# Kernel tuning notes

Measured on AMD Instinct MI355X. Metric: run time of the kernel, lower is better.

## Reference

```python
import math
import jax
import jax.numpy as jnp
from jax import lax

D_MODEL = 1024
BATCH = 1
SEQ = 16384
DEPTH = 4
DEC_BATCH = 8
DEC_SEQ = 64
PAST_LEN = 2048

CHUNK = 64
N_MIXERS = 2
N_GDN_LAYERS = (DEPTH + 1) // 2
N_SB_LAYERS = DEPTH // 2
MEM_TOKENS = 256
MEM_HEADS = 4
MEM_HEAD_DIM = 64
MEM_WIDTH = MEM_HEADS * MEM_HEAD_DIM
GDN_HEAD_DIM = 128
GDN_HEADS = 6
GDN_WIDTH = GDN_HEADS * GDN_HEAD_DIM
GDN_CONV = 4
GDN_CONV_CH = 3 * GDN_WIDTH
GDN_TOK_IN = 4 * GDN_WIDTH + 2 * GDN_HEADS
GDN_IN = GDN_TOK_IN + MEM_WIDTH
GDN_MIX = GDN_WIDTH + MEM_WIDTH
SB_HEAD_DIM = 128
SB_HEADS = 4
SB_WIDTH = SB_HEADS * SB_HEAD_DIM
SB_TOK_IN = 3 * SB_WIDTH
SB_IN = SB_TOK_IN + MEM_WIDTH
SB_MIX = SB_WIDTH + MEM_WIDTH
SB_BLOCK = 128
D_FF = 4 * D_MODEL
NORM_EPS = 1e-6


def rms_norm(x, gain):
    xf = x.astype(jnp.float32)
    y = xf * lax.rsqrt(jnp.mean(xf * xf, axis=-1, keepdims=True) + NORM_EPS)
    return (y * gain.astype(jnp.float32)).astype(x.dtype)


def l2_norm(x):
    xf = x.astype(jnp.float32)
    return (xf * lax.rsqrt(jnp.sum(xf * xf, axis=-1, keepdims=True) + NORM_EPS)).astype(x.dtype)


def causal_conv_silu(x, buf, w):
    t = x.shape[1]
    xp = jnp.concatenate([buf.astype(x.dtype), x], axis=1)
    y = xp[:, 0:t] * w[0]
    for j in range(1, GDN_CONV):
        y = y + xp[:, j:j + t] * w[j]
    return jax.nn.silu(y), xp[:, -(GDN_CONV - 1):]


def gdn_chunked(q, k, v, beta, g, s0, chunk):
    f32 = jnp.float32
    b, t, h, dk = q.shape
    dv = v.shape[-1]
    n = t // chunk

    def blocks(a):
        a = a.astype(f32).reshape((b, n, chunk, h) + a.shape[3:])
        return jnp.swapaxes(jnp.moveaxis(a, 2, 3), 0, 1)

    qc, kc, vc = blocks(q), blocks(k), blocks(v)
    bc = blocks(beta)
    gc = jnp.cumsum(blocks(g), axis=-1)
    idx = jnp.arange(chunk)
    causal = idx[:, None] >= idx[None, :]
    strict = idx[:, None] > idx[None, :]
    diff = gc[..., :, None] - gc[..., None, :]
    decay = jnp.where(causal, jnp.exp(jnp.where(causal, diff, 0.0)), 0.0)
    kb = kc * bc[..., None]
    lower = jnp.einsum('nbhid,nbhjd->nbhij', kb, kc) * jnp.where(strict, decay, 0.0)
    lhs = lower + jnp.eye(chunk, dtype=f32)
    rhs = jnp.concatenate([vc * bc[..., None], kb * jnp.exp(gc)[..., None]], axis=-1)
    sol = lax.linalg.triangular_solve(lhs, rhs, left_side=True, lower=True, unit_diagonal=True)
    u, w = sol[..., :dv], sol[..., dv:]
    a_intra = jnp.einsum('nbhid,nbhjd->nbhij', qc, kc) * decay
    q_dec = qc * jnp.exp(gc)[..., None]
    k_dec = kc * jnp.exp(gc[..., -1:] - gc)[..., None]
    g_last = jnp.exp(gc[..., -1])[..., None, None]

    def step(s, inp):
        u_c, w_c, a_c, qd_c, kd_c, gl_c = inp
        v_new = u_c - jnp.einsum('bhck,bhkv->bhcv', w_c, s)
        o_c = jnp.einsum('bhck,bhkv->bhcv', qd_c, s) + jnp.einsum('bhij,bhjv->bhiv', a_c, v_new)
        s = s * gl_c + jnp.einsum('bhck,bhcv->bhkv', kd_c, v_new)
        return s, o_c

    s_fin, o = lax.scan(step, s0.astype(f32), (u, w, a_intra, q_dec, k_dec, g_last))
    o = jnp.moveaxis(jnp.swapaxes(o, 0, 1), 2, 3).reshape(b, t, h, dv)
    return o, s_fin


def gdn_mixer(tok, conv_buf, s0, conv_w, a_log, dt_bias, o_gain):
    b, t, _ = tok.shape
    tw = GDN_WIDTH
    qkv_raw = tok[..., :3 * tw]
    z = tok[..., 3 * tw:4 * tw]
    b_raw = tok[..., 4 * tw:4 * tw + GDN_HEADS]
    a_raw = tok[..., 4 * tw + GDN_HEADS:]
    qkv, new_buf = causal_conv_silu(qkv_raw, conv_buf, conv_w)
    q, k, v = (u.reshape(b, t, GDN_HEADS, GDN_HEAD_DIM) for u in jnp.split(qkv, 3, axis=-1))
    q = l2_norm(q) * (GDN_HEAD_DIM ** -0.5)
    k = l2_norm(k)
    beta = jax.nn.sigmoid(b_raw.astype(jnp.float32))
    g = -jnp.exp(a_log.astype(jnp.float32)) * jax.nn.softplus(a_raw.astype(jnp.float32) + dt_bias.astype(jnp.float32))
    o, s_new = gdn_chunked(q, k, v, beta, g, s0, min(CHUNK, t))
    o = rms_norm(o.astype(tok.dtype), o_gain) * jax.nn.silu(z.reshape(b, t, GDN_HEADS, GDN_HEAD_DIM))
    return o.reshape(b, t, tw), new_buf, s_new.astype(tok.dtype)


def sb_qkv(tok, q_gain, k_gain):
    b, t, _ = tok.shape
    q, k, v = (u.reshape(b, t, SB_HEADS, SB_HEAD_DIM) for u in jnp.split(tok, 3, axis=-1))
    return rms_norm(q, q_gain) * (SB_HEAD_DIM ** -0.5), rms_norm(k, k_gain), v


def sb_attend(q, k_dg, v_dg, k_off, v_off):
    f32 = jnp.float32
    qn = q.shape[1]
    idx = jnp.arange(qn)
    strict = idx[:, None] > idx[None, :]
    incl = (idx[:, None] >= idx[None, :]).astype(f32)
    z_d = jnp.einsum('bqhd,bshd->bhqs', q, k_dg).astype(f32)
    m_d = jnp.where(strict, jnp.log1p(jnp.exp(z_d)), 0.0)
    c_d = jnp.einsum('bhqj,js->bhqs', m_d, incl)
    a_d = jnp.where(strict, jnp.exp(z_d - c_d), 0.0)
    out = jnp.einsum('bhqs,bshd->bqhd', a_d.astype(v_dg.dtype), v_dg)
    if k_off is not None:
        nb = k_off.shape[1]
        bi = jnp.arange(SB_BLOCK)
        incl_b = (bi[:, None] >= bi[None, :]).astype(f32)
        ni = jnp.arange(nb)
        later = (ni[:, None] > ni[None, :]).astype(f32)
        z_o = jnp.einsum('bqhd,bnshd->bhqns', q, k_off).astype(f32)
        m_o = jnp.log1p(jnp.exp(z_o))
        c_o = jnp.einsum('bhqnj,js->bhqns', m_o, incl_b)
        suf = jnp.einsum('bhqm,mn->bhqn', c_o[..., 0], later) + c_d[..., 0:1]
        a_o = jnp.exp(z_o - c_o - suf[..., None])
        out = out + jnp.einsum('bhqns,bnshd->bqhd', a_o.astype(v_off.dtype), v_off)
    return out


def sb_prompt(q, k, v):
    b, t, h, d = q.shape
    nb = t // SB_BLOCK
    outs = []
    for i in range(nb):
        lo, hi = i * SB_BLOCK, (i + 1) * SB_BLOCK
        if i == 0:
            k_off, v_off = None, None
        else:
            k_off = k[:, :lo].reshape(b, i, SB_BLOCK, h, d)
            v_off = v[:, :lo].reshape(b, i, SB_BLOCK, h, d)
        outs.append(sb_attend(q[:, lo:hi], k[:, lo:hi], v[:, lo:hi], k_off, v_off))
    return jnp.concatenate(outs, axis=1).reshape(b, t, h * d)


def memory_kv(mem, norm_g, w_kv, k_gain):
    b, m, _ = mem.shape
    kv = rms_norm(mem, norm_g) @ w_kv
    k, v = jnp.split(kv, 2, axis=-1)
    k = rms_norm(k.reshape(b, m, MEM_HEADS, MEM_HEAD_DIM), k_gain)
    return k, v.reshape(b, m, MEM_HEADS, MEM_HEAD_DIM)


def memory_attend(mq, mk, mv, q_gain):
    b, t, _ = mq.shape
    q = rms_norm(mq.reshape(b, t, MEM_HEADS, MEM_HEAD_DIM), q_gain)
    s = jnp.einsum('bthd,bmhd->bhtm', q, mk.astype(q.dtype)).astype(jnp.float32) * (MEM_HEAD_DIM ** -0.5)
    p = jax.nn.softmax(s, axis=-1).astype(q.dtype)
    return jnp.einsum('bhtm,bmhd->bthd', p, mv.astype(q.dtype)).reshape(b, t, MEM_WIDTH)


def sq_relu_mlp(h, w_up, w_down):
    a = jax.nn.relu(h @ w_up)
    return (a * a) @ w_down


def setup_inputs(seed: int = 0) -> dict:
    key = jax.random.key(seed)
    ks = jax.random.split(key, 27)
    f32 = jnp.float32
    nrm = lambda k, shape, s=1.0: s * jax.random.normal(k, shape, f32)
    gain = lambda k, shape: 1.0 + 0.02 * jax.random.normal(k, shape, f32)
    dt = jnp.exp(jax.random.uniform(ks[19], (N_GDN_LAYERS, GDN_HEADS), f32) * (math.log(0.1) - math.log(0.001)) + math.log(0.001))
    return {
        'x_prompt': nrm(ks[0], (BATCH, SEQ, D_MODEL)),
        'x_sample': nrm(ks[1], (DEC_BATCH, DEC_SEQ, D_MODEL)),
        'state_gdn_conv': nrm(ks[2], (N_GDN_LAYERS, DEC_BATCH, GDN_CONV - 1, GDN_CONV_CH)),
        'state_gdn_s': nrm(ks[3], (N_GDN_LAYERS, DEC_BATCH, GDN_HEADS, GDN_HEAD_DIM, GDN_HEAD_DIM), 0.1),
        'cache_sb_k': nrm(ks[4], (N_SB_LAYERS, DEC_BATCH, PAST_LEN, SB_HEADS, SB_HEAD_DIM)),
        'cache_sb_v': nrm(ks[5], (N_SB_LAYERS, DEC_BATCH, PAST_LEN, SB_HEADS, SB_HEAD_DIM)),
        'cache_mem_k': nrm(ks[6], (DEPTH, DEC_BATCH, MEM_TOKENS, MEM_HEADS, MEM_HEAD_DIM)),
        'cache_mem_v': nrm(ks[7], (DEPTH, DEC_BATCH, MEM_TOKENS, MEM_HEADS, MEM_HEAD_DIM)),
        'mem_prompt': nrm(ks[8], (BATCH, MEM_TOKENS, D_MODEL)),
        'norm_mix': gain(ks[9], (DEPTH, D_MODEL)),
        'norm_mem': gain(ks[10], (DEPTH, D_MODEL)),
        'norm_ffn': gain(ks[11], (DEPTH, D_MODEL)),
        'w_in_gdn': nrm(ks[12], (N_GDN_LAYERS, D_MODEL, GDN_IN), D_MODEL ** -0.5),
        'w_in_sb': nrm(ks[13], (N_SB_LAYERS, D_MODEL, SB_IN), D_MODEL ** -0.5),
        'w_mem_kv': nrm(ks[14], (DEPTH, D_MODEL, 2 * MEM_WIDTH), D_MODEL ** -0.5),
        'mem_q_gain': gain(ks[15], (DEPTH, MEM_HEAD_DIM)),
        'mem_k_gain': gain(ks[16], (DEPTH, MEM_HEAD_DIM)),
        'gdn_conv_w': nrm(ks[17], (N_GDN_LAYERS, GDN_CONV, GDN_CONV_CH), GDN_CONV ** -0.5),
        'gdn_a_log': jnp.log(jax.random.uniform(ks[18], (N_GDN_LAYERS, GDN_HEADS), f32, 1.0, 16.0)),
        'gdn_dt_bias': dt + jnp.log(-jnp.expm1(-dt)),
        'gdn_o_gain': gain(ks[20], (N_GDN_LAYERS, GDN_HEAD_DIM)),
        'sb_q_gain': gain(ks[21], (N_SB_LAYERS, SB_HEAD_DIM)),
        'sb_k_gain': gain(ks[22], (N_SB_LAYERS, SB_HEAD_DIM)),
        'w_out_gdn': nrm(ks[23], (N_GDN_LAYERS, GDN_MIX, D_MODEL), GDN_MIX ** -0.5),
        'w_out_sb': nrm(ks[26], (N_SB_LAYERS, SB_MIX, D_MODEL), SB_MIX ** -0.5),
        'w_up': nrm(ks[24], (DEPTH, D_MODEL, D_FF), D_MODEL ** -0.5),
        'w_down': nrm(ks[25], (DEPTH, D_FF, D_MODEL), D_FF ** -0.5),
    }


def reference(x_prompt, x_sample, state_gdn_conv, state_gdn_s, cache_sb_k, cache_sb_v, cache_mem_k, cache_mem_v,
              mem_prompt, norm_mix, norm_mem, norm_ffn, w_in_gdn, w_in_sb, w_mem_kv, mem_q_gain, mem_k_gain,
              gdn_conv_w, gdn_a_log, gdn_dt_bias, gdn_o_gain, sb_q_gain, sb_k_gain, w_out_gdn, w_out_sb, w_up, w_down):
    yp, ys = x_prompt, x_sample
    bp = x_prompt.shape[0]
    bs, t_new = x_sample.shape[0], x_sample.shape[1]
    past = cache_sb_k.shape[2]
    n_past_blk = past // SB_BLOCK
    pc, pst, pk, pv, pmk, pmv = [], [], [], [], [], []
    sc, sst, sk, sv = [], [], [], []
    for i in range(DEPTH):
        j = i // N_MIXERS
        mk, mv = memory_kv(mem_prompt, norm_mem[i], w_mem_kv[i], mem_k_gain[i])
        pmk.append(mk)
        pmv.append(mv)
# ... rest of the reference not shown
```

## Files before the change

### kernel.hip

```cpp
#include <hip/hip_runtime.h>
#include <hip/hip_cooperative_groups.h>
#include <cstdio>
#include <cstdint>
namespace cg = cooperative_groups;

typedef unsigned short bf16_t;
typedef short bf16x8 __attribute__((ext_vector_type(8)));
typedef float f32x16 __attribute__((ext_vector_type(16)));
typedef float f32x4 __attribute__((ext_vector_type(4)));
typedef unsigned u4 __attribute__((ext_vector_type(4)));
typedef unsigned u2 __attribute__((ext_vector_type(2)));
#define DEVI __device__ __forceinline__
__device__ __forceinline__ u4 mk4(unsigned a, unsigned b, unsigned c, unsigned d) { u4 r; r.x = a; r.y = b; r.z = c; r.w = d; return r; }
__device__ __forceinline__ u2 mk2(unsigned a, unsigned b) { u2 r; r.x = a; r.y = b; return r; }
#define MFMA32(a, b, c) __builtin_amdgcn_mfma_f32_32x32x16_bf16((a), (b), (c), 0, 0, 0)
#define LDS_BARRIER() do { asm volatile("s_waitcnt lgkmcnt(0)" ::: "memory"); __builtin_amdgcn_s_barrier(); } while (0)
#define GLOAD16(dst, ptr) asm volatile("global_load_dwordx4 %0, %1, off" : "=&v"(dst) : "v"(ptr) : "memory")
#define VMWAIT(n) asm volatile("s_waitcnt vmcnt(" #n ")" ::: "memory")
#define MFMA16(a, b, c) __builtin_amdgcn_mfma_f32_16x16x32_bf16((a), (b), (c), 0, 0, 0)

constexpr int DM = 1024, TP = 16384, TS = 512, TA = TP + TS, DFF = 4096;
constexpr int NP_GDN = 3456, NP_SB = 1792, MQ_GDN = 3200, MQ_SB = 1536;
constexpr int NCHUNK = 264, NITEM = NCHUNK * 6;
constexpr float EPS = 1e-6f;
// ... 224 lines not shown
template <int D>
DEVI void attn_store(bf16_t* Ks, bf16_t* Vt, const u4 (&kr)[D / 32], const u4 (&vr)[D / 32]) {
  const int tid = get_tid();
#pragma unroll
  for (int i = 0; i < D / 32; ++i) {
    const int c = tid + 256 * i, key = c / (D / 8), dch = c % (D / 8);
    *(u4*)(Ks + key * (D + 8) + dch * 8) = kr[i];
    const int kx = key ^ ((dch & 15) << 2);
    const unsigned w[4] = {vr[i].x, vr[i].y, vr[i].z, vr[i].w};
#pragma unroll
    for (int e = 0; e < 8; ++e) Vt[(dch * 8 + e) * 72 + kx] = (bf16_t)((w[e >> 1] >> (16 * (e & 1))) & 0xffffu);
  }
}

template <int D, int MODE>
DEVI void attn_item(const bf16_t* __restrict__ qsrc, int qpitch, int nq, const float* __restrict__ qgain, float qscale,
                    const KVSrc& segA, int nA, int qposA0, int maskA, const KVSrc& segB, int nB,
                    bf16_t* __restrict__ out, int opitch, unsigned char* smem, float* __restrict__ carry_out = nullptr) {
  constexpr int KPT = D + 8, NKS = D / 16, NDB = D / 32, NCH = D / 32;
  constexpr int STAGE = 64 * KPT + D * 72;
  const int tid = get_tid(), lane = tid & 63, wave = tid >> 6, l31 = lane & 31, lh = lane >> 5;
  bf16_t* sbase = (bf16_t*)smem;
  const bool active = wave * 32 < nq;
  bf16x8 qf[NKS];
  {
    float qv[NKS][8]; float ss = 0.f;
    const bf16_t* qp = qsrc + (size_t)(wave * 32 + l31) * qpitch + lh * 8;
#pragma unroll
    for (int ks = 0; ks < NKS; ++ks) {
      u4 u = mk4(0, 0, 0, 0);
      if (active) u = *(const u4*)(qp + ks * 16);
      const unsigned w[4] = {u.x, u.y, u.z, u.w};
#pragma unroll
      for (int e = 0; e < 4; ++e) { qv[ks][2 * e] = lo2f(w[e]); qv[ks][2 * e + 1] = hi2f(w[e]); }
#pragma unroll
      for (int e = 0; e < 8; ++e) ss += qv[ks][e] * qv[ks][e];
    }
    ss += __shfl_xor(ss, 32);
    const float sc = rsqrtf(ss * (1.f / D) + EPS) * qscale;
#pragma unroll
    for (int ks = 0; ks < NKS; ++ks) {
      const float4 g0 = *(const float4*)(qgain + ks * 16 + lh * 8), g1 = *(const float4*)(qgain + ks * 16 + lh * 8 + 4);
      u4 u;
      u.x = pk2(qv[ks][0] * sc * g0.x, qv[ks][1] * sc * g0.y); u.y = pk2(qv[ks][2] * sc * g0.z, qv[ks][3] * sc * g0.w);
      u.z = pk2(qv[ks][4] * sc * g1.x, qv[ks][5] * sc * g1.y); u.w = pk2(qv[ks][6] * sc * g1.z, qv[ks][7] * sc * g1.w);
      qf[ks] = as_frag(u);
    }
  }
  f32x16 oacc[NDB];
#pragma unroll
  for (int db = 0; db < NDB; ++db)
#pragma unroll
    for (int r = 0; r < 16; ++r) oacc[db][r] = 0.f;
  float carry = 0.f, mx = -1e30f, lsum = 0.f;
  const int ntot = nA + nB;
  const int qpos = qposA0 + wave * 32 + l31;
  u4 kr[NCH], vr[NCH];
  {
    const bool inA = 0 < nA; const int tix = inA ? nA - 1 : nB - 1;
    attn_load<D>(inA ? segA : segB, tix * 64, kr, vr);
    __syncthreads();
    attn_store<D>(sbase, sbase + 64 * KPT, kr, vr);
    __syncthreads();
  }
  for (int it = 0; it < ntot; ++it) {
    const int cur = it & 1;
    if (it + 1 < ntot) {
      const bool nInA = (it + 1) < nA; const int tix = nInA ? nA - 2 - it : nB - 1 - (it + 1 - nA);
      attn_load<D>(nInA ? segA : segB, tix * 64, kr, vr);
    }
    const bool inA = it < nA;
    const int kbase = inA ? (nA - 1 - it) * 64 : 0;
    const bf16_t* Ks = sbase + cur * STAGE;
    const bf16_t* Vt = Ks + 64 * KPT;
    const bool mneed = inA && maskA && (kbase + 63 >= qposA0 + wave * 32);
    const bool skip = !active || (inA && maskA && (kbase > qposA0 + wave * 32 + 31));
    if (!skip) {
      bf16x8 pf[2][2];
      if (MODE == 0) {
        float after = carry;
#pragma unroll
        for (int rt = 1; rt >= 0; --rt) {
          f32x16 z;
#pragma unroll
          for (int r = 0; r < 16; ++r) z[r] = 0.f;
#pragma unroll
          for (int ks = 0; ks < NKS; ++ks) {
            const bf16x8 a = *(const bf16x8*)(Ks + (rt * 32 + l31) * KPT + ks * 16 + lh * 8);
            z = MFMA32(a, qf[ks], z);
          }
          float m[16];
#pragma unroll
          for (int i = 0; i < 16; ++i) {
            float mm = lg2(1.f + ex2(z[i]));
            if (mneed) { const int key = kbase + rt * 32 + (i >> 2) * 8 + lh * 4 + (i & 3); if (key >= qpos) mm = 0.f; }
            m[i] = mm;
          }
          float a_[16];
#pragma unroll
          for (int g = 3; g >= 0; --g) {
            const float s4 = (m[g * 4] + m[g * 4 + 1]) + (m[g * 4 + 2] + m[g * 4 + 3]);
            const float p4 = __shfl_xor(s4, 32);
            float c = after + (lh == 0 ? p4 : 0.f);
            after += s4 + p4;
#pragma unroll
            for (int e = 3; e >= 0; --e) {
              c += m[g * 4 + e];
              float av = ex2(z[g * 4 + e] - c);
              if (mneed) { const int key = kbase + rt * 32 + g * 8 + lh * 4 + e; if (key >= qpos) av = 0.f; }
              a_[g * 4 + e] = av;
            }
          }
#pragma unroll
          for (int s2 = 0; s2 < 2; ++s2)
            pf[rt][s2] = as_frag(mk4(pk2(a_[8 * s2 + 0], a_[8 * s2 + 1]), pk2(a_[8 * s2 + 2], a_[8 * s2 + 3]), pk2(a_[8 * s2 + 4], a_[8 * s2 + 5]), pk2(a_[8 * s2 + 6], a_[8 * s2 + 7])));
        }
        carry = after;
      } else {
        f32x16 z[2];
#pragma unroll
        for (int rt = 0; rt < 2; ++rt) {
          f32x16 zt;
#pragma unroll
          for (int r = 0; r < 16; ++r) zt[r] = 0.f;
#pragma unroll
          for (int ks = 0; ks < NKS; ++ks) {
            const bf16x8 a = *(const bf16x8*)(Ks + (rt * 32 + l31) * KPT + ks * 16 + lh * 8);
            zt = MFMA32(a, qf[ks], zt);
          }
          z[rt] = zt;
        }
        float tm = z[0][0];
#pragma unroll
        for (int rt = 0; rt < 2; ++rt)
#pragma unroll
          for (int i = 0; i < 16; ++i) tm = fmaxf(tm, z[rt][i]);
        tm = fmaxf(tm, __shfl_xor(tm, 32));
        const float nm = fmaxf(mx, tm);
        const float alpha = ex2(mx - nm);
        mx = nm;
        float ps = 0.f;
        float a_[2][16];
#pragma unroll
        for (int rt = 0; rt < 2; ++rt)
#pragma unroll
          for (int i = 0; i < 16; ++i) { a_[rt][i] = ex2(z[rt][i] - nm); ps += a_[rt][i]; }
        lsum = lsum * alpha + ps;
#pragma unroll
        for (int db = 0; db < NDB; ++db)
#pragma unroll
          for (int r = 0; r < 16; ++r) oacc[db][r] *= alpha;
#pragma unroll
        for (int rt = 0; rt < 2; ++rt)
#pragma unroll
          for (int s2 = 0; s2 < 2; ++s2)
            pf[rt][s2] = as_frag(mk4(pk2(a_[rt][8 * s2 + 0], a_[rt][8 * s2 + 1]), pk2(a_[rt][8 * s2 + 2], a_[rt][8 * s2 + 3]), pk2(a_[rt][8 * s2 + 4], a_[rt][8 * s2 + 5]), pk2(a_[rt][8 * s2 + 6], a_[rt][8 * s2 + 7])));
      }
#pragma unroll
      for (int db = 0; db < NDB; ++db) {
        const int d = db * 32 + l31, sw = ((d >> 3) & 15) << 2;
#pragma unroll
        for (int rt = 0; rt < 2; ++rt)
#pragma unroll
          for (int s = 0; s < 2; ++s) {
// ... 126 lines not shown
    }
  }
  {
    const int l31 = lane & 31, lh = lane >> 5, ri = wave >> 1, cj = wave & 1;
    f32x16 kk, qk;
#pragma unroll
    for (int r = 0; r < 16; ++r) { kk[r] = 0.f; qk[r] = 0.f; }
#pragma unroll
    for (int ks = 0; ks < 8; ++ks) {
      const bf16x8 ak = *(const bf16x8*)(kn + (ri * 32 + l31) * 136 + ks * 16 + lh * 8);
      const bf16x8 aq = *(const bf16x8*)(qn + (ri * 32 + l31) * 136 + ks * 16 + lh * 8);
      const bf16x8 bk = *(const bf16x8*)(kn + (cj * 32 + l31) * 136 + ks * 16 + lh * 8);
      kk = MFMA32(ak, bk, kk); qk = MFMA32(aq, bk, qk);
    }
    const int jj = cj * 32 + l31; const float gj = sgc[jj];
#pragma unroll
    for (int r = 0; r < 16; ++r) {
      const int ii = ri * 32 + (r >> 2) * 8 + lh * 4 + (r & 3);
      const float dec = ii >= jj ? __expf(sgc[ii] - gj) : 0.f;
      sL[ii * 64 + jj] = ii > jj ? sbeta[ii] * kk[r] * dec : 0.f;
      gAI[ii * 64 + jj] = f2bf(qk[r] * dec);
    }
  }
  __syncthreads();
  {
    float x[64];
    if (tid < 128) {
      const int ch = 1536 + h * 128 + tid;
      const float w0 = convw[ch], w1 = convw[2304 + ch], w2 = convw[2 * 2304 + ch], w3 = convw[3 * 2304 + ch];
      float xm3, xm2, xm1;
      if (samp) { xm3 = cstate[ch]; xm2 = cstate[2304 + ch]; xm1 = cstate[2 * 2304 + ch]; }
      else if (ci == 0) { xm3 = xm2 = xm1 = 0.f; }
      else { xm3 = bf2f(Pc[-(ptrdiff_t)3 * NP + ch]); xm2 = bf2f(Pc[-(ptrdiff_t)2 * NP + ch]); xm1 = bf2f(Pc[-(ptrdiff_t)NP + ch]); }
#pragma unroll
      for (int tt = 0; tt < 64; ++tt) {
        const float x0 = bf2f(Pc[(size_t)tt * NP + ch]);
        const float y = w0 * xm3 + w1 * xm2 + w2 * xm1 + w3 * x0;
        x[tt] = silu(y) * sbeta[tt];
        xm3 = xm2; xm2 = xm1; xm1 = x0;
        if ((tt & 7) == 7) __builtin_amdgcn_sched_barrier(0);
      }
    } else {
#pragma unroll
      for (int tt = 0; tt < 64; ++tt) { x[tt] = bf2f(kn[tt * 136 + tid - 128]) * sbeta[tt] * segc[tt]; if ((tt & 7) == 7) __builtin_amdgcn_sched_barrier(0); }
    }
#pragma unroll
    for (int i = 1; i < 64; ++i) {
      float a = x[i];
#pragma unroll
      for (int jx = 0; jx < i; ++jx) a -= sL[i * 64 + jx] * x[jx];
      x[i] = a;
      __builtin_amdgcn_sched_barrier(0);
    }
    bf16_t* dst = (tid < 128 ? gU : gW) + (tid & 127);
#pragma unroll
    for (int tt = 0; tt < 64; ++tt) { dst[tt * 128] = f2bf(x[tt]); if ((tt & 7) == 7) __builtin_amdgcn_sched_barrier(0); }
  }
}

struct ScanFrags { u4 w[4], qd[4], ai[2], kdt[2][2]; unsigned u[4]; float gl; };
DEVI void scan_load(const KP& p, int item, int wave, int lane, int sl, ScanFrags& f) {
  const int n = lane & 15, g = lane >> 4;
  const unsigned char* gi = p.ws + WS_G + (size_t)item * G_ITEM;
  const bf16_t* gU = (const bf16_t*)gi; const bf16_t* gW = gU + 8192; const bf16_t* gQD = gW + 8192; const bf16_t* gKDT = gQD + 8192; const bf16_t* gAI = gKDT + 8192;
#pragma unroll
  for (int s = 0; s < 4; ++s) { GLOAD16(f.w[s], gW + (16 * wave + n) * 128 + 32 * s + 8 * g); GLOAD16(f.qd[s], gQD + (16 * wave + n) * 128 + 32 * s + 8 * g); }
#pragma unroll
  for (int s = 0; s < 2; ++s) {
    GLOAD16(f.ai[s], gAI + (16 * wave + n) * 64 + 32 * s + 8 * g);
#pragma unroll
    for (int tt = 0; tt < 2; ++tt) GLOAD16(f.kdt[tt][s], gKDT + (32 * wave + 16 * tt + n) * 64 + 32 * s + 8 * g);
  }
  const bf16_t* up = gU + (16 * wave + 4 * g) * 128 + sl * 16 + n;
#pragma unroll
  for (int r = 0; r < 4; ++r) asm volatile("global_load_ushort %0, %1, off" : "=&v"(f.u[r]) : "v"(up + r * 128) : "memory");
  const float* glp = (const float*)(p.ws + WS_GL) + item;
  asm volatile("global_load_dword %0, %1, off" : "=&v"(f.gl) : "v"(glp) : "memory");
}
DEVI void scan_wait19(ScanFrags& f) {
  asm volatile("s_waitcnt vmcnt(19)"
               : "+v"(f.w[0]), "+v"(f.w[1]), "+v"(f.w[2]), "+v"(f.w[3]), "+v"(f.qd[0]), "+v"(f.qd[1]), "+v"(f.qd[2]), "+v"(f.qd[3]),
                 "+v"(f.ai[0]), "+v"(f.ai[1]), "+v"(f.kdt[0][0]), "+v"(f.kdt[0][1]), "+v"(f.kdt[1][0]), "+v"(f.kdt[1][1]),
                 "+v"(f.u[0]), "+v"(f.u[1]), "+v"(f.u[2]), "+v"(f.u[3]), "+v"(f.gl)
               :: "memory");
}
DEVI void scan_keep(const ScanFrags& f) {
#pragma unroll
  for (int s = 0; s < 4; ++s) asm volatile("" :: "v"(f.w[s]), "v"(f.qd[s]));
#pragma unroll
  for (int s = 0; s < 2; ++s) asm volatile("" :: "v"(f.ai[s]), "v"(f.kdt[0][s]), "v"(f.kdt[1][s]));
  asm volatile("" :: "v"(f.u[0]), "v"(f.u[1]), "v"(f.u[2]), "v"(f.u[3]), "v"(f.gl));
}
DEVI void scan_step(const ScanFrags& f, f32x4 (&sacc)[2], bf16_t* St, bf16_t* Vnt, bf16_t* O, int t0, int h, int sl, int wave, int n, int g) {
  bf16x8 sf[4];
#pragma unroll
  for (int s = 0; s < 4; ++s) sf[s] = *(const bf16x8*)(St + n * 136 + 32 * s + 8 * g);
  f32x4 wsa = {0.f, 0.f, 0.f, 0.f}, oa = {0.f, 0.f, 0.f, 0.f};
#pragma unroll
  for (int s = 0; s < 4; ++s) wsa = MFMA16(as_frag(f.w[s]), sf[s], wsa);
  float vn[4];
  vn[0] = lo2f(f.u[0]) - wsa[0]; vn[1] = lo2f(f.u[1]) - wsa[1]; vn[2] = lo2f(f.u[2]) - wsa[2]; vn[3] = lo2f(f.u[3]) - wsa[3];
  { u2 o; o.x = pk2(vn[0], vn[1]); o.y = pk2(vn[2], vn[3]); *(u2*)(Vnt + n * 72 + 16 * wave + 4 * g) = o; }
#pragma unroll
  for (int s = 0; s < 4; ++s) oa = MFMA16(as_frag(f.qd[s]), sf[s], oa);
  LDS_BARRIER();
  bf16x8 vf[2];
#pragma unroll
  for (int s = 0; s < 2; ++s) vf[s] = *(const bf16x8*)(Vnt + n * 72 + 32 * s + 8 * g);
#pragma unroll
  for (int s = 0; s < 2; ++s) oa = MFMA16(as_frag(f.ai[s]), vf[s], oa);
#pragma unroll
  for (int r = 0; r < 4; ++r) O[(size_t)(t0 + 16 * wave + 4 * g + r) * 768 + h * 128 + sl * 16 + n] = f2bf(oa[r]);
#pragma unroll
  for (int tt = 0; tt < 2; ++tt) {
#pragma unroll
    for (int r = 0; r < 4; ++r) sacc[tt][r] *= f.gl;
#pragma unroll
    for (int s = 0; s < 2; ++s) sacc[tt] = MFMA16(as_frag(f.kdt[tt][s]), vf[s], sacc[tt]);
    u2 o; o.x = pk2(sacc[tt][0], sacc[tt][1]); o.y = pk2(sacc[tt][2], sacc[tt][3]);
    *(u2*)(St + n * 136 + 32 * wave + 16 * tt + 4 * g) = o;
  }
  LDS_BARRIER();
}
DEVI void gdn_scan_stream(const KP& p, int j, int ci0, int nch, int h, int sl, const float* s0, float* sout, bf16_t* O, unsigned char* smem) {
  const int tid = get_tid(), lane = tid & 63, wave = tid >> 6, n = lane & 15, g = lane >> 4;
  bf16_t* St = (bf16_t*)smem;
  bf16_t* Vnt = St + 16 * 136;
  f32x4 sacc[2];
#pragma unroll
  for (int tt = 0; tt < 2; ++tt)
#pragma unroll
    for (int r = 0; r < 4; ++r) sacc[tt][r] = s0 ? s0[(size_t)(32 * wave + 16 * tt + 4 * g + r) * 128 + sl * 16 + n] : 0.f;
  __syncthreads();
#pragma unroll
  for (int tt = 0; tt < 2; ++tt) { u2 o; o.x = pk2(sacc[tt][0], sacc[tt][1]); o.y = pk2(sacc[tt][2], sacc[tt][3]); *(u2*)(St + n * 136 + 32 * wave + 16 * tt + 4 * g) = o; }
  ScanFrags f0, f1;
#define CL(c) ((ci0 + (((c) < nch) ? (c) : nch - 1)) * 6 + h)
#define T0(c) (((ci0 + (c)) >= 256) ? TP + (ci0 + (c) - 256) * 64 : (ci0 + (c)) * 64)
  VMWAIT(0);
  scan_load(p, CL(0), wave, lane, sl, f0);
  LDS_BARRIER();
  for (int c = 0; c < nch; c += 2) {
    scan_load(p, CL(c + 1), wave, lane, sl, f1); scan_wait19(f0);
    scan_step(f0, sacc, St, Vnt, O, T0(c), h, sl, wave, n, g);
    if (c + 1 < nch) {
      scan_load(p, CL(c + 2), wave, lane, sl, f0); scan_wait19(f1);
      scan_step(f1, sacc, St, Vnt, O, T0(c + 1), h, sl, wave, n, g);
    }
  }
  VMWAIT(0);
  scan_keep(f0); scan_keep(f1);
#undef CL
#undef T0
#pragma unroll
  for (int tt = 0; tt < 2; ++tt)
#pragma unroll
    for (int r = 0; r < 4; ++r) sout[(size_t)(32 * wave + 16 * tt + 4 * g + r) * 128 + sl * 16 + n] = sacc[tt][r];
}

DEVI int next_item(unsigned* ctr) {
  __shared__ int s_item;
  __syncthreads();
  if (get_tid() == 0) s_item = (int)atomicAdd(ctr, 1u);
  __syncthreads();
  return s_item;
}

DEVI unsigned xcc_id() { return (unsigned)__builtin_amdgcn_s_getreg((3 << 11) | 20) & 0xFu; }
DEVI unsigned ld_relaxed(unsigned* p) { return __hip_atomic_load(p, __ATOMIC_RELAXED, __HIP_MEMORY_SCOPE_AGENT); }
DEVI void gbar_setup(unsigned* ctr, unsigned nb, unsigned* sb) {
  if (get_tid() == 0) {
    const unsigned x = xcc_id();
    __hip_atomic_fetch_add(ctr + 544 + 8 * x, 1u, __ATOMIC_RELAXED, __HIP_MEMORY_SCOPE_AGENT);
    unsigned nx, mine;
    for (;;) {
      unsigned sum = 0; nx = 0; mine = 0;
      for (unsigned j = 0; j < 16; ++j) { const unsigned c = ld_relaxed(ctr + 544 + 8 * j); sum += c; nx += c ? 1u : 0u; mine = (j == x) ? c : mine; }
      if (sum == nb) break;
      __builtin_amdgcn_s_sleep(2);
    }
    sb[0] = x; sb[1] = mine; sb[2] = nx;
  }
  __syncthreads();
}
DEVI void gbar(unsigned* ctr, unsigned* sb, unsigned& gen) {
  asm volatile("s_waitcnt vmcnt(0)" ::: "memory");
  __syncthreads();
  gen++;
  if (get_tid() == 0) {
    const unsigned x = sb[0], nloc = sb[1], nx = sb[2];
    const unsigned old = __hip_atomic_fetch_add(ctr + 704 + 8 * x, 1u, __ATOMIC_RELAXED, __HIP_MEMORY_SCOPE_AGENT);
    if (old + 1u == gen * nloc) {
      __builtin_amdgcn_fence(__ATOMIC_RELEASE, "agent");
      asm volatile("s_waitcnt vmcnt(0)" ::: "memory");
      __hip_atomic_fetch_add(ctr + 528, 1u, __ATOMIC_RELAXED, __HIP_MEMORY_SCOPE_AGENT);
    }
    while (ld_relaxed(ctr + 528) < gen * nx) __builtin_amdgcn_s_sleep(2);
    __builtin_amdgcn_fence(__ATOMIC_ACQUIRE, "agent");
    asm volatile("s_waitcnt vmcnt(0)" ::: "memory");
  }
  __syncthreads();
}
#ifndef ONLY
#define ENAB(k) true
#else
#define ENAB(k) ((ONLY) == (k))
#endif
__global__ void __launch_bounds__(256, 2) mk_fwd(KP p) {
  __shared__ __attribute__((aligned(16))) unsigned char smem[73728];
  cg::grid_group grid = cg::this_grid();
  const int bid = blockIdx.x, nb = gridDim.x;
  const int ngw = nb * 4;
  unsigned char* ws = p.ws;
  unsigned* ctr = (unsigned*)(ws + WS_CTR);
  float* Y = p.out + O_YP;
  bf16_t* XN = (bf16_t*)(ws + WS_XN);
  bf16_t* MIX = (bf16_t*)(ws + WS_MIX);
  bf16_t* Pb = (bf16_t*)(ws + WS_P);
  bf16_t* Hb = (bf16_t*)(ws + WS_H);
  bool did = false;
  unsigned bgen = 0;
  __shared__ unsigned s_bar[4];
  gbar_setup(ctr, nb, s_bar);
  grid.sync();
  for (int ph = p.ph_lo; ph < p.ph_hi; ++ph) {
    const int layer = ph == 0 ? 0 : (ph - 1) / 9, sub = ph == 0 ? -1 : (ph - 1) % 9;
    const int kind = layer & 1, j = layer >> 1;
    if (sub == 8 && layer == 3) continue;
    if (did) gbar(ctr, s_bar, bgen);
    did = true;
    const int tid = get_tid(), lane = tid & 63, wave = tid >> 6, gw = bid * 4 + wave;
    (void)tid;
    const int np = kind ? NP_SB : NP_GDN, mqoff = kind ? MQ_SB : MQ_GDN, mixp = kind ? 768 : 1024, mixoff = kind ? 512 : 768;
    if (ph == 0 && ENAB(0)) {
      int base = 0;
      convert_group(base, bid, nb, p.in[12], (bf16_t*)(ws + WS_WIG), 2, 1024, 3340, 3456, 3084, 116, smem);
      convert_group(base, bid, nb, p.in[13], (bf16_t*)(ws + WS_WIS), 2, 1024, 1792, 1792, 1 << 30, 0, smem);
      convert_group(base, bid, nb, p.in[14], (bf16_t*)(ws + WS_WKV), 4, 1024, 512, 512, 1 << 30, 0, smem);
      convert_group(base, bid, nb, p.in[23], (bf16_t*)(ws + WS_WOG), 2, 1024, 1024, 1024, 1 << 30, 0, smem);
      convert_group(base, bid, nb, p.in[24], (bf16_t*)(ws + WS_WOS), 2, 768, 1024, 1024, 1 << 30, 0, smem);
      convert_group(base, bid, nb, p.in[25], (bf16_t*)(ws + WS_WUP), 4, 1024, 4096, 4096, 1 << 30, 0, smem);
      convert_group(base, bid, nb, p.in[26], (bf16_t*)(ws + WS_WDN), 4, 4096, 1024, 1024, 1 << 30, 0, smem);
      for (int r = gw; r < TA; r += ngw) norm_row(r < TP ? p.in[0] + (size_t)r * DM : p.in[1] + (size_t)(r - TP) * DM, p.in[9], XN + (size_t)r * DM, lane);
      for (int i = bid * 256 + tid; i < TS * DM / 4; i += nb * 256) ((float4*)(Y + (size_t)TP * DM))[i] = ((const float4*)p.in[1])[i];
      for (int r = gw; r < 1024; r += ngw) norm_row(p.in[8] + (size_t)(r & 255) * DM, p.in[10] + (r >> 8) * DM, (bf16_t*)(ws + WS_MEMN) + (size_t)r * DM, lane);
    } else if (sub == 0 && ENAB(1)) {
      EpiArgs ea{}; ea.cb = Pb; ea.ldc = np;
      const bf16_t* wt = kind ? (const bf16_t*)(ws + WS_WIS) + (size_t)j * 1792 * 1024 : (const bf16_t*)(ws + WS_WIG) + (size_t)j * 3456 * 1024;
      gemm_phase<0>(XN, DM, wt, 1024, TA, np, ea, smem);
      if (layer == 0) {
        for (int t = bid; t < 32; t += nb) {
          const int l = t >> 3, r = t & 7;
          EpiArgs e2{}; e2.cf = (float*)(ws + WS_MEMKV) + (size_t)l * 256 * 512; e2.ldc = 512;
          gemm_tile<3>((const bf16_t*)(ws + WS_MEMN) + (size_t)l * 256 * DM, DM, (const bf16_t*)(ws + WS_WKV) + (size_t)l * 512 * DM, DM, 1024, (r >> 2) << 7, (r & 3) << 7, e2, smem);
        }
      }
    } else if (sub == 1 && ENAB(2)) {
      if (layer == 0) {
        const float* kv = (const float*)(ws + WS_MEMKV);
        for (int it = gw; it < 4096; it += ngw) {
          const int l = it >> 10, m = (it >> 2) & 255, hh = it & 3;
          const float kx = kv[((size_t)l * 256 + m) * 512 + hh * 64 + lane], vx = kv[((size_t)l * 256 + m) * 512 + 256 + hh * 64 + lane];
          const float ss = wave_sum(kx * kx);
          p.out[O_PMK + ((size_t)l * 256 + m) * 256 + hh * 64 + lane] = kx * rsqrtf(ss * (1.f / 64.f) + EPS) * p.in[16][l * 64 + lane];
          p.out[O_PMV + ((size_t)l * 256 + m) * 256 + hh * 64 + lane] = vx;
        }
      }
      if (kind == 0) {
        for (int it = bid; it < NITEM; it += nb) gdn_prep_item(p, j, it / 6, it % 6, Pb, smem);
      } else {
        bf16_t* Kb = (bf16_t*)(ws + WS_G);
        const float* kg = p.in[22] + j * 128;
        for (int t = gw; t < TA; t += ngw) {
          const bf16_t* pr = Pb + (size_t)t * np;
          const u4 ku = *(const u4*)(pr + 512 + lane * 8), vu = *(const u4*)(pr + 1024 + lane * 8);
          float kf[8] = {lo2f(ku.x), hi2f(ku.x), lo2f(ku.y), hi2f(ku.y), lo2f(ku.z), hi2f(ku.z), lo2f(ku.w), hi2f(ku.w)};
          float ss = 0.f;
#pragma unroll
          for (int e = 0; e < 8; ++e) ss += kf[e] * kf[e];
          ss += __shfl_xor(ss, 1); ss += __shfl_xor(ss, 2); ss += __shfl_xor(ss, 4); ss += __shfl_xor(ss, 8);
          const float sc = rsqrtf(ss * (1.f / 128.f) + EPS);
          const int c0 = (lane & 15) * 8;
#pragma unroll
          for (int e = 0; e < 8; ++e) kf[e] *= sc * kg[c0 + e];
          float* ok = t < TP ? p.out + O_PSK + ((size_t)j * TP + t) * 512 : p.out + O_SSK + ((size_t)j * TS + (t - TP)) * 512;
          float* ov = t < TP ? p.out + O_PSV + ((size_t)j * TP + t) * 512 : p.out + O_SSV + ((size_t)j * TS + (t - TP)) * 512;
          *(float4*)(ok + lane * 8) = make_float4(kf[0], kf[1], kf[2], kf[3]); *(float4*)(ok + lane * 8 + 4) = make_float4(kf[4], kf[5], kf[6], kf[7]);
          *(float4*)(ov + lane * 8) = make_float4(lo2f(vu.x), hi2f(vu.x), lo2f(vu.y), hi2f(vu.y)); *(float4*)(ov + lane * 8 + 4) = make_float4(lo2f(vu.z), hi2f(vu.z), lo2f(vu.w), hi2f(vu.w));
          *(u4*)(Kb + (size_t)t * 512 + lane * 8) = mk4(pk2(kf[0], kf[1]), pk2(kf[2], kf[3]), pk2(kf[4], kf[5]), pk2(kf[6], kf[7]));
        }
      }
    } else if (sub == 2 && ENAB(3)) {
      unsigned* c = ctr + layer * 4;
      if (kind == 0) {
        bf16_t* O = XN;
        if (bid < 64 && (bid & 7) < 6) {
          const int h = bid & 7, sl = bid >> 3;
          gdn_scan_stream(p, j, 0, 256, h, sl, nullptr, p.out + O_PGS + ((size_t)j * 6 + h) * 16384, O, smem);
        }
        for (;;) {
          const int it = next_item(c);
          if (it >= 384 + 544) break;
          if (it < 384) { const int b = it / 48, r = it % 48, h = r >> 3, sl = r & 7;
            gdn_scan_stream(p, j, 256 + b, 1, h, sl, p.in[3] + (((size_t)j * 8 + b) * 6 + h) * 16384, p.out + O_SGS + (((size_t)j * 8 + b) * 6 + h) * 16384, O, smem);
          } else mem_attn_item(p, layer, it - 384, Pb, np, mqoff, MIX, mixp, mixoff, smem);
        }
      } else {
        const bf16_t* Kb = (const bf16_t*)(ws + WS_G);
        bf16_t* OFAR = (bf16_t*)(ws + WS_G + (32ull << 20));
        float* CARRY = (float*)(ws + WS_G + (64ull << 20));
        const float qs = 0.08838834764831845f * LOG2E;
        for (;;) {
          const int it = next_item(c);
          if (it >= 768 + 32 + 544) break;
          if (it < 768) {
            int qb, idx, whole;
            if (it < 640) { const int pr = it / 20, r = it % 20; if (r < 8) { qb = 127 - 2 * pr; idx = r; whole = 0; } else if (r < 12) { qb = 63 - pr; idx = r - 8; whole = 1; } else { qb = 126 - 2 * pr; idx = r - 12; whole = 0; } }
            else { qb = 31 - ((it - 640) >> 2); idx = (it - 640) & 3; whole = 1; }
            const int h = whole ? idx : (idx >> 1), far = whole ? 0 : (idx & 1), near_ = (!whole && !far);
            const int nAi = whole ? 2 * qb + 2 : qb + 1, koff = near_ ? (qb + 1) * 64 : 0;
            KVSrc s; s.k = Kb + (size_t)koff * 512 + h * 128; s.v = Pb + (size_t)koff * np + 1024 + h * 128; s.kpitch = 512; s.vpitch = np; s.f32 = 0;
            bf16_t* op = far ? OFAR + (size_t)(qb * 128) * 512 + h * 128 : MIX + (size_t)(qb * 128) * mixp + h * 128;
            float* co = near_ ? CARRY + (size_t)(qb * 128) * 4 + h : nullptr;
            attn_item<128, 0>(Pb + (size_t)(qb * 128) * np + h * 128, np, 128, p.in[21] + j * 128, qs, s, nAi, qb * 128 - koff, far ? 0 : 1, s, 0, op, far ? 512 : mixp, smem, co);
          } else if (it < 800) {
            const int b = (it - 768) >> 2, h = it & 3, t0 = TP + b * 64;
            KVSrc sa; sa.k = Kb + (size_t)t0 * 512 + h * 128; sa.v = Pb + (size_t)t0 * np + 1024 + h * 128; sa.kpitch = 512; sa.vpitch = np; sa.f32 = 0;
            KVSrc sb; sb.k = p.in[4] + ((size_t)j * 8 + b) * 2048 * 512 + h * 128; sb.v = p.in[5] + ((size_t)j * 8 + b) * 2048 * 512 + h * 128; sb.kpitch = 512; sb.vpitch = 512; sb.f32 = 1;
            attn_item<128, 0>(Pb + (size_t)t0 * np + h * 128, np, 64, p.in[21] + j * 128, qs, sa, 1, 0, 1, sb, 32,
                              MIX + (size_t)t0 * mixp + h * 128, mixp, smem);
          } else mem_attn_item(p, layer, it - 800, Pb, np, mqoff, MIX, mixp, mixoff, smem);
        }
      }
    } else if (sub == 3 && kind == 1) {
      const bf16_t* OFAR = (const bf16_t*)(ws + WS_G + (32ull << 20));
      const float* CARRY = (const float*)(ws + WS_G + (64ull << 20));
      for (int t = TP / 2 + gw; t < TP; t += ngw) {
        const u4 a = *(const u4*)(MIX + (size_t)t * mixp + lane * 8), b = *(const u4*)(OFAR + (size_t)t * 512 + lane * 8);
        const float sc = ex2(-CARRY[(size_t)t * 4 + (lane >> 4)]);
        u4 o;
        o.x = pk2(lo2f(a.x) + sc * lo2f(b.x), hi2f(a.x) + sc * hi2f(b.x)); o.y = pk2(lo2f(a.y) + sc * lo2f(b.y), hi2f(a.y) + sc * hi2f(b.y));
        o.z = pk2(lo2f(a.z) + sc * lo2f(b.z), hi2f(a.z) + sc * hi2f(b.z)); o.w = pk2(lo2f(a.w) + sc * lo2f(b.w), hi2f(a.w) + sc * hi2f(b.w));
        *(u4*)(MIX + (size_t)t * mixp + lane * 8) = o;
      }
    } else if (sub == 3 && ENAB(4)) {
      const bf16_t* O = XN;
      const float* og = p.in[20] + j * 128;
      for (int it = gw; it < TA * 6; it += ngw) {
        const int t = it / 6, h = it % 6;
        const unsigned ou = *(const unsigned*)(O + (size_t)t * 768 + h * 128 + lane * 2);
        const unsigned zu = *(const unsigned*)(Pb + (size_t)t * np + 2304 + h * 128 + lane * 2);
        const float o0 = lo2f(ou), o1 = hi2f(ou), z0 = lo2f(zu), z1 = hi2f(zu);
        const float ss = wave_sum(o0 * o0 + o1 * o1);
        const float sc = rsqrtf(ss * (1.f / 128.f) + EPS);
        *(unsigned*)(MIX + (size_t)t * 1024 + h * 128 + lane * 2) = pk2(o0 * sc * og[lane * 2] * silu(z0), o1 * sc * og[lane * 2 + 1] * silu(z1));
      }
    } else if (sub == 4 && ENAB(5)) {
      EpiArgs ea{}; ea.yout = Y;
      if (layer == 0) { ea.res0 = p.in[0]; ea.res1 = p.in[1]; } else { ea.res0 = Y; ea.res1 = nullptr; }
      const bf16_t* wt = kind ? (const bf16_t*)(ws + WS_WOS) + (size_t)j * 1024 * 768 : (const bf16_t*)(ws + WS_WOG) + (size_t)j * 1024 * 1024;
      gemm_phase_res(MIX, mixp, wt, mixp, ea, smem);
    } else if (sub == 5) {
      norm_all(Y, p.in[11] + layer * DM, XN, gw, ngw, lane);
    } else if (sub == 6 && ENAB(6)) {
      EpiArgs ea{}; ea.cb = Hb; ea.ldc = DFF;
      gemm_phase<2>(XN, DM, (const bf16_t*)(ws + WS_WUP) + (size_t)layer * 4096 * 1024, 1024, TA, 4096, ea, smem);
    } else if (sub == 7 && ENAB(7)) {
      EpiArgs ea{}; ea.yout = Y; ea.res0 = Y; ea.res1 = nullptr;
      gemm_phase_res(Hb, DFF, (const bf16_t*)(ws + WS_WDN) + (size_t)layer * 1024 * 4096, 4096, ea, smem);
    } else if (sub == 8) {
      norm_all(Y, p.in[9] + (layer + 1) * DM, XN, gw, ngw, lane);
    }
  }
}

extern "C" void kernel_launch(void* const* d_in, const int* in_sizes, int n_in, void* d_out, int out_size, void* d_ws, size_t ws_size, hipStream_t stream) {
  static int grid_blocks = 0;
  if (!grid_blocks) {
    int dev = 0, cus = 0, per_cu = 0;
    (void)hipGetDevice(&dev);
    (void)hipDeviceGetAttribute(&cus, hipDeviceAttributeMultiprocessorCount, dev);
    (void)hipOccupancyMaxActiveBlocksPerMultiprocessor(&per_cu, mk_fwd, 256, 0);
    if (per_cu > 2) per_cu = 2;
    if (per_cu < 1) per_cu = 1;
    grid_blocks = cus * per_cu;
    if (ws_size < WS_END) fprintf(stderr, "kernel_launch: workspace too small: %zu < %zu\n", ws_size, (size_t)WS_END);
  }
  (void)hipMemsetAsync((char*)d_ws + WS_CTR, 0, 4096, stream);
  KP p{};
  for (int i = 0; i < 27; ++i) p.in[i] = (const float*)d_in[i];
  p.out = (float*)d_out; p.ws = (unsigned char*)d_ws; p.ph_lo = 0; p.ph_hi = 37;
  void* args[] = {&p};
  hipError_t e = hipLaunchCooperativeKernel((void*)mk_fwd, dim3(grid_blocks), dim3(256), args, 0, stream);
  if (e != hipSuccess) fprintf(stderr, "cooperative launch failed: %s (grid %d)\n", hipGetErrorString(e), grid_blocks);
}
```

Baseline: 5.805 ms.

## Use multiplicative stick-breaking, vectorize U stores, triple-buffer scan loads, backoff barrier

```diff
diff --git a/kernel.hip b/kernel.hip
--- a/kernel.hip
+++ b/kernel.hip
@@ -300,7 +300,7 @@
   for (int db = 0; db < NDB; ++db)
 #pragma unroll
     for (int r = 0; r < 16; ++r) oacc[db][r] = 0.f;
-  float carry = 0.f, mx = -1e30f, lsum = 0.f;
+  float carry = 1.f, mx = -1e30f, lsum = 0.f;
   const int ntot = nA + nB;
   const int qpos = qposA0 + wave * 32 + l31;
   u4 kr[NCH], vr[NCH];
@@ -337,27 +337,22 @@
             const bf16x8 a = *(const bf16x8*)(Ks + (rt * 32 + l31) * KPT + ks * 16 + lh * 8);
             z = MFMA32(a, qf[ks], z);
           }
-          float m[16];
+          float ee[16], rr[16];
 #pragma unroll
           for (int i = 0; i < 16; ++i) {
-            float mm = lg2(1.f + ex2(z[i]));
-            if (mneed) { const int key = kbase + rt * 32 + (i >> 2) * 8 + lh * 4 + (i & 3); if (key >= qpos) mm = 0.f; }
-            m[i] = mm;
+            float e = ex2(z[i]);
+            if (mneed) { const int key = kbase + rt * 32 + (i >> 2) * 8 + lh * 4 + (i & 3); if (key >= qpos) e = 0.f; }
+            ee[i] = e; rr[i] = __builtin_amdgcn_rcpf(1.f + e);
           }
           float a_[16];
 #pragma unroll
           for (int g = 3; g >= 0; --g) {
-            const float s4 = (m[g * 4] + m[g * 4 + 1]) + (m[g * 4 + 2] + m[g * 4 + 3]);
+            const float s4 = (rr[g * 4] * rr[g * 4 + 1]) * (rr[g * 4 + 2] * rr[g * 4 + 3]);
             const float p4 = __shfl_xor(s4, 32);
-            float c = after + (lh == 0 ? p4 : 0.f);
-            after += s4 + p4;
-#pragma unroll
-            for (int e = 3; e >= 0; --e) {
-              c += m[g * 4 + e];
-              float av = ex2(z[g * 4 + e] - c);
-              if (mneed) { const int key = kbase + rt * 32 + g * 8 + lh * 4 + e; if (key >= qpos) av = 0.f; }
-              a_[g * 4 + e] = av;
-            }
+            float c = lh == 0 ? after * p4 : after;
+            after *= s4 * p4;
+#pragma unroll
+            for (int e = 3; e >= 0; --e) { c *= rr[g * 4 + e]; a_[g * 4 + e] = ee[g * 4 + e] * c; }
           }
 #pragma unroll
           for (int s2 = 0; s2 < 2; ++s2)
@@ -590,13 +585,21 @@
       x[i] = a;
       __builtin_amdgcn_sched_barrier(0);
     }
-    bf16_t* dst = (tid < 128 ? gU : gW) + (tid & 127);
-#pragma unroll
-    for (int tt = 0; tt < 64; ++tt) { dst[tt * 128] = f2bf(x[tt]); if ((tt & 7) == 7) __builtin_amdgcn_sched_barrier(0); }
-  }
-}
-
-struct ScanFrags { u4 w[4], qd[4], ai[2], kdt[2][2]; unsigned u[4]; float gl; };
+    if (tid < 128) {
+#pragma unroll
+      for (int t8 = 0; t8 < 8; ++t8) {
+        *(u4*)(gU + tid * 64 + t8 * 8) = mk4(pk2(x[t8 * 8], x[t8 * 8 + 1]), pk2(x[t8 * 8 + 2], x[t8 * 8 + 3]), pk2(x[t8 * 8 + 4], x[t8 * 8 + 5]), pk2(x[t8 * 8 + 6], x[t8 * 8 + 7]));
+        __builtin_amdgcn_sched_barrier(0);
+      }
+    } else {
+      bf16_t* dst = gW + (tid & 127);
+#pragma unroll
+      for (int tt = 0; tt < 64; ++tt) { dst[tt * 128] = f2bf(x[tt]); if ((tt & 7) == 7) __builtin_amdgcn_sched_barrier(0); }
+    }
+  }
+}
+
+struct ScanFrags { u4 w[4], qd[4], ai[2], kdt[2][2]; u2 u; float gl; };
 DEVI void scan_load(const KP& p, int item, int wave, int lane, int sl, ScanFrags& f) {
   const int n = lane & 15, g = lane >> 4;
   const unsigned char* gi = p.ws + WS_G + (size_t)item * G_ITEM;
@@ -609,17 +612,16 @@
 #pragma unroll
     for (int tt = 0; tt < 2; ++tt) GLOAD16(f.kdt[tt][s], gKDT + (32 * wave + 16 * tt + n) * 64 + 32 * s + 8 * g);
   }
-  const bf16_t* up = gU + (16 * wave + 4 * g) * 128 + sl * 16 + n;
-#pragma unroll
-  for (int r = 0; r < 4; ++r) asm volatile("global_load_ushort %0, %1, off" : "=&v"(f.u[r]) : "v"(up + r * 128) : "memory");
+  const bf16_t* up = gU + (sl * 16 + n) * 64 + 16 * wave + 4 * g;
+  asm volatile("global_load_dwordx2 %0, %1, off" : "=&v"(f.u) : "v"(up) : "memory");
   const float* glp = (const float*)(p.ws + WS_GL) + item;
   asm volatile("global_load_dword %0, %1, off" : "=&v"(f.gl) : "v"(glp) : "memory");
 }
-DEVI void scan_wait19(ScanFrags& f) {
-  asm volatile("s_waitcnt vmcnt(19)"
+DEVI void scan_wait32(ScanFrags& f) {
+  asm volatile("s_waitcnt vmcnt(32)"
                : "+v"(f.w[0]), "+v"(f.w[1]), "+v"(f.w[2]), "+v"(f.w[3]), "+v"(f.qd[0]), "+v"(f.qd[1]), "+v"(f.qd[2]), "+v"(f.qd[3]),
                  "+v"(f.ai[0]), "+v"(f.ai[1]), "+v"(f.kdt[0][0]), "+v"(f.kdt[0][1]), "+v"(f.kdt[1][0]), "+v"(f.kdt[1][1]),
-                 "+v"(f.u[0]), "+v"(f.u[1]), "+v"(f.u[2]), "+v"(f.u[3]), "+v"(f.gl)
+                 "+v"(f.u), "+v"(f.gl)
                :: "memory");
 }
 DEVI void scan_keep(const ScanFrags& f) {
@@ -627,7 +629,7 @@
   for (int s = 0; s < 4; ++s) asm volatile("" :: "v"(f.w[s]), "v"(f.qd[s]));
 #pragma unroll
   for (int s = 0; s < 2; ++s) asm volatile("" :: "v"(f.ai[s]), "v"(f.kdt[0][s]), "v"(f.kdt[1][s]));
-  asm volatile("" :: "v"(f.u[0]), "v"(f.u[1]), "v"(f.u[2]), "v"(f.u[3]), "v"(f.gl));
+  asm volatile("" :: "v"(f.u), "v"(f.gl));
 }
 DEVI void scan_step(const ScanFrags& f, f32x4 (&sacc)[2], bf16_t* St, bf16_t* Vnt, bf16_t* O, int t0, int h, int sl, int wave, int n, int g) {
   bf16x8 sf[4];
@@ -637,7 +639,7 @@
 #pragma unroll
   for (int s = 0; s < 4; ++s) wsa = MFMA16(as_frag(f.w[s]), sf[s], wsa);
   float vn[4];
-  vn[0] = lo2f(f.u[0]) - wsa[0]; vn[1] = lo2f(f.u[1]) - wsa[1]; vn[2] = lo2f(f.u[2]) - wsa[2]; vn[3] = lo2f(f.u[3]) - wsa[3];
+  vn[0] = lo2f(f.u.x) - wsa[0]; vn[1] = hi2f(f.u.x) - wsa[1]; vn[2] = lo2f(f.u.y) - wsa[2]; vn[3] = hi2f(f.u.y) - wsa[3];
   { u2 o; o.x = pk2(vn[0], vn[1]); o.y = pk2(vn[2], vn[3]); *(u2*)(Vnt + n * 72 + 16 * wave + 4 * g) = o; }
 #pragma unroll
   for (int s = 0; s < 4; ++s) oa = MFMA16(as_frag(f.qd[s]), sf[s], oa);
@@ -672,22 +674,27 @@
   __syncthreads();
 #pragma unroll
   for (int tt = 0; tt < 2; ++tt) { u2 o; o.x = pk2(sacc[tt][0], sacc[tt][1]); o.y = pk2(sacc[tt][2], sacc[tt][3]); *(u2*)(St + n * 136 + 32 * wave + 16 * tt + 4 * g) = o; }
-  ScanFrags f0, f1;
+  ScanFrags f0, f1, f2;
 #define CL(c) ((ci0 + (((c) < nch) ? (c) : nch - 1)) * 6 + h)
 #define T0(c) (((ci0 + (c)) >= 256) ? TP + (ci0 + (c) - 256) * 64 : (ci0 + (c)) * 64)
   VMWAIT(0);
   scan_load(p, CL(0), wave, lane, sl, f0);
+  scan_load(p, CL(1), wave, lane, sl, f1);
   LDS_BARRIER();
-  for (int c = 0; c < nch; c += 2) {
-    scan_load(p, CL(c + 1), wave, lane, sl, f1); scan_wait19(f0);
+  for (int c = 0; c < nch; c += 3) {
+    scan_load(p, CL(c + 2), wave, lane, sl, f2); scan_wait32(f0);
     scan_step(f0, sacc, St, Vnt, O, T0(c), h, sl, wave, n, g);
     if (c + 1 < nch) {
-      scan_load(p, CL(c + 2), wave, lane, sl, f0); scan_wait19(f1);
+      scan_load(p, CL(c + 3), wave, lane, sl, f0); scan_wait32(f1);
       scan_step(f1, sacc, St, Vnt, O, T0(c + 1), h, sl, wave, n, g);
     }
+    if (c + 2 < nch) {
+      scan_load(p, CL(c + 4), wave, lane, sl, f1); scan_wait32(f2);
+      scan_step(f2, sacc, St, Vnt, O, T0(c + 2), h, sl, wave, n, g);
+    }
   }
   VMWAIT(0);
-  scan_keep(f0); scan_keep(f1);
+  scan_keep(f0); scan_keep(f1); scan_keep(f2);
 #undef CL
 #undef T0
 #pragma unroll
@@ -733,7 +740,9 @@
       asm volatile("s_waitcnt vmcnt(0)" ::: "memory");
       __hip_atomic_fetch_add(ctr + 528, 1u, __ATOMIC_RELAXED, __HIP_MEMORY_SCOPE_AGENT);
     }
-    while (ld_relaxed(ctr + 528) < gen * nx) __builtin_amdgcn_s_sleep(2);
+    for (unsigned it = 0; ld_relaxed(ctr + 528) < gen * nx; ++it) {
+      if (it < 8) __builtin_amdgcn_s_sleep(4); else if (it < 24) __builtin_amdgcn_s_sleep(32); else __builtin_amdgcn_s_sleep(127);
+    }
     __builtin_amdgcn_fence(__ATOMIC_ACQUIRE, "agent");
     asm volatile("s_waitcnt vmcnt(0)" ::: "memory");
   }
@@ -767,10 +776,9 @@
     if (sub == 8 && layer == 3) continue;
     if (did) gbar(ctr, s_bar, bgen);
     did = true;
-    const int tid = get_tid(), lane = tid & 63, wave = tid >> 6, gw = bid * 4 + wave;
-    (void)tid;
     const int np = kind ? NP_SB : NP_GDN, mqoff = kind ? MQ_SB : MQ_GDN, mixp = kind ? 768 : 1024, mixoff = kind ? 512 : 768;
     if (ph == 0 && ENAB(0)) {
+      const int tid = get_tid(), lane = tid & 63, gw = bid * 4 + (tid >> 6); (void)tid; (void)lane; (void)gw;
       int base = 0;
       convert_group(base, bid, nb, p.in[12], (bf16_t*)(ws + WS_WIG), 2, 1024, 3340, 3456, 3084, 116, smem);
       convert_group(base, bid, nb, p.in[13], (bf16_t*)(ws + WS_WIS), 2, 1024, 1792, 1792, 1 << 30, 0, smem);
@@ -794,6 +802,7 @@
         }
       }
     } else if (sub == 1 && ENAB(2)) {
+      const int tid = get_tid(), lane = tid & 63, gw = bid * 4 + (tid >> 6); (void)tid; (void)lane; (void)gw;
       if (layer == 0) {
         const float* kv = (const float*)(ws + WS_MEMKV);
         for (int it = gw; it < 4096; it += ngw) {
@@ -871,17 +880,19 @@
         }
       }
     } else if (sub == 3 && kind == 1) {
+      const int tid = get_tid(), lane = tid & 63, gw = bid * 4 + (tid >> 6); (void)tid; (void)lane; (void)gw;
       const bf16_t* OFAR = (const bf16_t*)(ws + WS_G + (32ull << 20));
       const float* CARRY = (const float*)(ws + WS_G + (64ull << 20));
       for (int t = TP / 2 + gw; t < TP; t += ngw) {
         const u4 a = *(const u4*)(MIX + (size_t)t * mixp + lane * 8), b = *(const u4*)(OFAR + (size_t)t * 512 + lane * 8);
-        const float sc = ex2(-CARRY[(size_t)t * 4 + (lane >> 4)]);
+        const float sc = CARRY[(size_t)t * 4 + (lane >> 4)];
         u4 o;
         o.x = pk2(lo2f(a.x) + sc * lo2f(b.x), hi2f(a.x) + sc * hi2f(b.x)); o.y = pk2(lo2f(a.y) + sc * lo2f(b.y), hi2f(a.y) + sc * hi2f(b.y));
         o.z = pk2(lo2f(a.z) + sc * lo2f(b.z), hi2f(a.z) + sc * hi2f(b.z)); o.w = pk2(lo2f(a.w) + sc * lo2f(b.w), hi2f(a.w) + sc * hi2f(b.w));
         *(u4*)(MIX + (size_t)t * mixp + lane * 8) = o;
       }
     } else if (sub == 3 && ENAB(4)) {
+      const int tid = get_tid(), lane = tid & 63, gw = bid * 4 + (tid >> 6); (void)tid; (void)lane; (void)gw;
       const bf16_t* O = XN;
       const float* og = p.in[20] + j * 128;
       for (int it = gw; it < TA * 6; it += ngw) {
@@ -899,6 +910,7 @@
       const bf16_t* wt = kind ? (const bf16_t*)(ws + WS_WOS) + (size_t)j * 1024 * 768 : (const bf16_t*)(ws + WS_WOG) + (size_t)j * 1024 * 1024;
       gemm_phase_res(MIX, mixp, wt, mixp, ea, smem);
     } else if (sub == 5) {
+      const int tid = get_tid(), lane = tid & 63, gw = bid * 4 + (tid >> 6); (void)tid; (void)lane; (void)gw;
       norm_all(Y, p.in[11] + layer * DM, XN, gw, ngw, lane);
     } else if (sub == 6 && ENAB(6)) {
       EpiArgs ea{}; ea.cb = Hb; ea.ldc = DFF;
@@ -907,6 +919,7 @@
       EpiArgs ea{}; ea.yout = Y; ea.res0 = Y; ea.res1 = nullptr;
       gemm_phase_res(Hb, DFF, (const bf16_t*)(ws + WS_WDN) + (size_t)layer * 1024 * 4096, 4096, ea, smem);
     } else if (sub == 8) {
+      const int tid = get_tid(), lane = tid & 63, gw = bid * 4 + (tid >> 6); (void)tid; (void)lane; (void)gw;
       norm_all(Y, p.in[9] + (layer + 1) * DM, XN, gw, ngw, lane);
     }
   }
```

Result: faster. 5.688 ms (-2.0%).
